# Optimization experiments

Measured on AMD Instinct MI355X. Metric: run time of the kernel, lower is better.

The kernel has to match this reference:

```python
import math
import jax
import jax.numpy as jnp
from jax import lax
import numpy as np

D_MODEL = 1024
BATCH = 16
SEQ = 256
DEPTH = 2
DEC_BATCH = 8
DEC_SEQ = 4096
PAST_LEN = 512

GRID_W = 64
N_EVEN = (DEPTH + 1) // 2
N_ODD = DEPTH // 2
EPS = 1e-6
NEG_INF = -1e30
QBLK = 128
ROPE_THETA = 10000.0

D_SSD = D_MODEL
SSD_HEADDIM = 64
SSD_HEADS = D_SSD // SSD_HEADDIM
SSD_GROUPS = 4
SSD_HPG = SSD_HEADS // SSD_GROUPS
SSD_STATE = 128
SSD_CHUNK = 128
D_CONV = 5
CONV_CH = D_SSD + 2 * SSD_GROUPS * SSD_STATE
D_POOL = D_MODEL
POOL_WINDOWS = (2, 4, 8, 16)
POOL_GROUP = D_POOL // len(POOL_WINDOWS)
IN_EVEN = D_SSD + CONV_CH + 2 * SSD_HEADS + 2 * D_POOL
DIFF_HEADS = 8
DIFF_HD = 64
W_DIFF = DIFF_HEADS * 2 * DIFF_HD
WIN_HEADS = 16
WIN_KV = 4
WIN_GROUP = WIN_HEADS // WIN_KV
WIN_HD = 64
WINDOW = 128
WIN_BLK = 128
W_WIN = WIN_HEADS * WIN_HD
IN_ODD = 4 * W_DIFF + 2 * W_WIN + 2 * WIN_KV * WIN_HD


def rmsnorm(x, g=None):
    xf = x.astype(jnp.float32)
    y = (xf * lax.rsqrt(jnp.mean(xf * xf, axis=-1, keepdims=True) + EPS)).astype(x.dtype)
    return y if g is None else y * g


def split_cols(u, sizes):
    offs = np.cumsum(sizes)[:-1].tolist()
    return jnp.split(u, offs, axis=-1)


def split_blocks(a, axis):
    t = a.shape[axis]
    a = a.reshape(a.shape[:axis] + (t // QBLK, QBLK) + a.shape[axis + 1:])
    return jnp.moveaxis(a, axis, 0)


def merge_blocks(a, axis):
    a = jnp.moveaxis(a, 0, axis)
    return a.reshape(a.shape[:axis] + (a.shape[axis] * a.shape[axis + 1],) + a.shape[axis + 2:])


def ada_mod(cvec, w, b):
    m = (jax.nn.silu(cvec) @ w + b)[:, None, :]
    return jnp.split(m, 3, axis=-1)


def modulated_norm(x, shift, scale):
    return rmsnorm(x) * (1 + scale) + shift


def axial_rope_tables(t_len, d):
    n_rows = t_len // GRID_W
    row = jnp.repeat(jnp.arange(n_rows), GRID_W).astype(jnp.float32)
    col = jnp.tile(jnp.arange(GRID_W), n_rows).astype(jnp.float32)
    nf = d // 4
    inv = ROPE_THETA ** (-jnp.arange(nf, dtype=jnp.float32) / nf)
    ang = jnp.stack([row[:, None] * inv, col[:, None] * inv], axis=1)
    return jnp.cos(ang), jnp.sin(ang)


def apply_axial_rope(x, cos, sin):
    nf = cos.shape[-1]
    shp = x.shape
    xr = x.reshape(shp[:-1] + (2, 2, nf))
    x1, x2 = xr[..., 0, :], xr[..., 1, :]
    c, s = cos.astype(x.dtype), sin.astype(x.dtype)
    out = jnp.stack([x1 * c - x2 * s, x2 * c + x1 * s], axis=-2)
    return out.reshape(shp)


def centred_dwconv(x, w, b):
    pad = D_CONV // 2
    y = lax.conv_general_dilated(x, w[:, None, :], window_strides=(1,), padding=[(pad, pad)],
                                 dimension_numbers=('NWC', 'WIO', 'NWC'),
                                 feature_group_count=x.shape[-1])
    return y + b


def ssd_scan(x, dt, A, Bm, Cm, h0):
    bsz, t_len = x.shape[:2]
    nc = t_len // SSD_CHUNK

    def chunk(a):
        return a.reshape((bsz, nc, SSD_CHUNK) + a.shape[2:])

    a = chunk(dt.astype(jnp.float32) * A.astype(jnp.float32))
    xdt = chunk(x * dt[..., None])
    Bc, Cc = chunk(Bm), chunk(Cm)
    a_cs = jnp.cumsum(a, axis=2)
    a_cs_t = jnp.moveaxis(a_cs, 2, -1)
    seg = a_cs_t[..., :, None] - a_cs_t[..., None, :]
    lower = jnp.tril(jnp.ones((SSD_CHUNK, SSD_CHUNK), dtype=bool))
    l_mat = jnp.exp(jnp.where(lower, seg, NEG_INF))
    cb = jnp.einsum('bclgn,bcsgn->bcgls', Cc, Bc)
    y_diag = jnp.einsum('bcgrls,bcsgrp->bclgrp', cb[:, :, :, None] * l_mat, xdt)
    decay_to_end = jnp.exp(a_cs[:, :, -1:] - a_cs)
    states = jnp.einsum('bclgn,bclgr,bclgrp->bcgrpn', Bc, decay_to_end, xdt)
    chunk_decay = jnp.exp(a_cs[:, :, -1])

    def step(h, inp):
        st, dec = inp
        return h * dec[..., None, None] + st, h

    h_final, h_prev = lax.scan(step, h0.astype(states.dtype),
                               (jnp.moveaxis(states, 1, 0), jnp.moveaxis(chunk_decay, 1, 0)))
    h_prev = jnp.moveaxis(h_prev, 0, 1)
    y_off = jnp.einsum('bclgn,bcgrpn,bclgr->bclgrp', Cc, h_prev, jnp.exp(a_cs))
    y = (y_diag + y_off).reshape(x.shape)
    return y.astype(x.dtype), h_final.astype(x.dtype)


def pool_mixer(xb, pool_w, pool_scale):
    bsz, t_len, _ = xb.shape
    ng = len(POOL_WINDOWS)
    xg = xb.reshape(bsz, t_len, ng, POOL_GROUP).astype(jnp.float32)
    cs = jnp.concatenate([jnp.zeros((bsz, 1, ng, POOL_GROUP), jnp.float32), jnp.cumsum(xg, axis=1)], axis=1)
    win = np.array(POOL_WINDOWS)
    left = win // 2
    right = win - 1 - left
    t = jnp.arange(t_len)
    lo = jnp.clip(t[None, :] - left[:, None], 0, t_len)
    hi = jnp.clip(t[None, :] + right[:, None] + 1, 0, t_len)
    gi = jnp.arange(ng)[:, None]
    s = cs[:, hi, gi] - cs[:, lo, gi]
    mean = s / (hi - lo).astype(jnp.float32)[None, :, :, None]
    pooled = (jnp.moveaxis(mean, 1, 2) - xg).astype(xb.dtype)
    y = jnp.einsum('btgc,gcd->btgd', pooled, pool_w).reshape(bsz, t_len, D_POOL)
    return y * pool_scale


def even_mixer(h, w_in, conv_w, conv_b, A_log, dt_bias, D_skip, norm_g, pool_w, pool_scale, w_out, h0_fwd, h0_bwd):
    bsz, t_len, _ = h.shape
    u = h @ w_in
    z_a, xbc, dt_raw, z_b, x_b = split_cols(u, [D_SSD, CONV_CH, 2 * SSD_HEADS, D_POOL, D_POOL])
    xbc = jax.nn.silu(centred_dwconv(xbc, conv_w, conv_b))
    xs, Bm, Cm = split_cols(xbc, [D_SSD, SSD_GROUPS * SSD_STATE, SSD_GROUPS * SSD_STATE])
    xs = xs.reshape(bsz, t_len, SSD_GROUPS, SSD_HPG, SSD_HEADDIM)
    Bm = Bm.reshape(bsz, t_len, SSD_GROUPS, SSD_STATE)
    Cm = Cm.reshape(bsz, t_len, SSD_GROUPS, SSD_STATE)
    dt = jax.nn.softplus(dt_raw.reshape(bsz, t_len, 2, SSD_GROUPS, SSD_HPG)
                         + dt_bias.reshape(2, SSD_GROUPS, SSD_HPG))
    A = -jnp.exp(A_log.reshape(2, SSD_GROUPS, SSD_HPG))

    def to_grp(s):
        return s.reshape(bsz, SSD_GROUPS, SSD_HPG, SSD_HEADDIM, SSD_STATE)

    def flip(a):
        return jnp.flip(a, axis=1)

    y_f, h_f = ssd_scan(xs, dt[:, :, 0], A[0], Bm, Cm, to_grp(h0_fwd))
    y_b, h_b = ssd_scan(flip(xs), flip(dt[:, :, 1]), A[1], flip(Bm), flip(Cm), to_grp(h0_bwd))
    y = y_f + flip(y_b) + xs * D_skip.reshape(SSD_GROUPS, SSD_HPG, 1)
    y_ssd = rmsnorm(y.reshape(bsz, t_len, D_SSD) * jax.nn.silu(z_a), norm_g)
    y_pool = pool_mixer(x_b, pool_w, pool_scale) * jax.nn.silu(z_b)
    out = jnp.concatenate([y_ssd, y_pool], axis=-1) @ w_out
    return (out,
            h_f.reshape(bsz, SSD_HEADS, SSD_HEADDIM, SSD_STATE),
            h_b.reshape(bsz, SSD_HEADS, SSD_HEADDIM, SSD_STATE))


def odd_project(h, w_in):
    bsz, t_len, _ = h.shape
    u = h @ w_in
    qc, kc, vc, zc, qd, kd, vd, zd = split_cols(
        u, [W_DIFF, W_DIFF, W_DIFF, W_DIFF, W_WIN, WIN_KV * WIN_HD, WIN_KV * WIN_HD, W_WIN])
    qc = qc.reshape(bsz, t_len, DIFF_HEADS, 2, DIFF_HD).transpose(0, 2, 3, 1, 4)
    kc = kc.reshape(bsz, t_len, DIFF_HEADS, 2, DIFF_HD).transpose(0, 2, 3, 1, 4)
    vc = vc.reshape(bsz, t_len, DIFF_HEADS, 2 * DIFF_HD).transpose(0, 2, 1, 3)
    qd = qd.reshape(bsz, t_len, WIN_KV, WIN_GROUP, WIN_HD).transpose(0, 2, 3, 1, 4)
    kd = kd.reshape(bsz, t_len, WIN_KV, WIN_HD).transpose(0, 2, 1, 3)
    vd = vd.reshape(bsz, t_len, WIN_KV, WIN_HD).transpose(0, 2, 1, 3)
    return qc, kc, vc, zc, qd, kd, vd, zd


def diff_lambda(lam_params, layer_idx):
    lam_init = 0.8 - 0.6 * math.exp(-0.3 * layer_idx)
    lq1, lk1, lq2, lk2 = lam_params[0], lam_params[1], lam_params[2], lam_params[3]
    lam = (jnp.exp(jnp.sum(lq1 * lk1).astype(jnp.float32))
           - jnp.exp(jnp.sum(lq2 * lk2).astype(jnp.float32)) + lam_init)
    return lam, lam_init


def diff_attention(q, k, v, lam):
    scale = DIFF_HD ** -0.5

    def block(qb):
        s = jnp.einsum('bhiqd,bhikd->bhiqk', qb, k).astype(jnp.float32) * scale
        p = jax.nn.softmax(s, axis=-1)
        attn = p[:, :, 0] - lam * p[:, :, 1]
        return jnp.einsum('bhqk,bhkv->bhqv', attn.astype(v.dtype), v)

    out = lax.map(block, split_blocks(q, axis=3))
    return merge_blocks(out, axis=2)


def sink_attention(q, k, v, sink):
    scale = WIN_HD ** -0.5
    sk = sink.astype(jnp.float32)[None, :, :, None, None]

    def block(qb):
        s = jnp.einsum('bkgqd,bkld->bkgql', qb, k).astype(jnp.float32) * scale
        logits = jnp.concatenate([s, jnp.broadcast_to(sk, s.shape[:-1] + (1,))], axis=-1)
        p = jax.nn.softmax(logits, axis=-1)[..., :-1]
        return jnp.einsum('bkgql,bkld->bkgqd', p.astype(v.dtype), v)

    out = lax.map(block, split_blocks(q, axis=3))
    return merge_blocks(out, axis=3)


def window_sink_attention(q, k, v, k_ctx, v_ctx, sink):
    t_len = q.shape[3]
    nb = t_len // WIN_BLK
    n_ctx = k_ctx.shape[2]
    scale = WIN_HD ** -0.5
    pad = ((0, 0), (0, 0), (WIN_BLK, WIN_BLK), (0, 0))
    k_pad = jnp.pad(k, pad)
    v_pad = jnp.pad(v, pad)
    sk = sink.astype(jnp.float32)[None, :, :, None, None]

    def block(i):
        start = i * WIN_BLK
        qb = lax.dynamic_slice_in_dim(q, start, WIN_BLK, axis=3)
        kw = lax.dynamic_slice_in_dim(k_pad, start, 3 * WIN_BLK, axis=2)
# ... rest of the reference not shown
```

## Files before the change

kernel.hip:

```cpp
#include <hip/hip_runtime.h>
#include <hip/hip_cooperative_groups.h>
#include <cstdio>
#include <cstdint>
namespace cg = cooperative_groups;

#define DI __device__ __forceinline__
#define LAS __attribute__((address_space(3)))
typedef unsigned short bf16_t;
typedef short bf16x8 __attribute__((ext_vector_type(8)));
typedef short s16x4 __attribute__((ext_vector_type(4)));
typedef float f32x2 __attribute__((ext_vector_type(2)));
typedef float f32x4 __attribute__((ext_vector_type(4)));
typedef float f32x16 __attribute__((ext_vector_type(16)));
typedef unsigned u32x2 __attribute__((ext_vector_type(2)));
typedef unsigned u32x4 __attribute__((ext_vector_type(4)));
typedef __bf16 bf16x2_t __attribute__((ext_vector_type(2)));
typedef LAS unsigned char* ldsp;

constexpr int DM = 1024;
constexpr int R_CTX = 4096, R_ALL = 36864;
constexpr int GRP_ROW0[2] = {0, 20480};
constexpr int GRP_ROWS[2] = {20480, 16384};
constexpr int MAXROWS = 20480;
constexpr int N_E = 5376;
constexpr int N_O = 6656;
constexpr float EPS = 1e-6f;
constexpr float C2 = 0.125f * 1.4426950408889634f;
constexpr float LOG2E = 1.4426950408889634f;

constexpr size_t MiB = 1u << 20;
constexpr size_t WS_MOD = 0;
constexpr size_t WS_ROPE = 256 * 1024;
constexpr size_t WS_LAM = 300 * 1024;
constexpr size_t WS_BIAS1 = 320 * 1024;
constexpr size_t WS_SSY = 600 * 1024;
constexpr size_t WS_SS1 = 700 * 1024;
constexpr size_t WS_WT_IN_E = 1 * MiB;
constexpr size_t WS_WT_OUT_E = 12 * MiB;
constexpr size_t WS_WT_IN_O = 16 * MiB;
constexpr size_t WS_WT_OUT_O = 29 * MiB;
constexpr size_t WS_WT_POOL = 33 * MiB;
constexpr size_t WS_CK = 34 * MiB;
constexpr size_t WS_CV = 42 * MiB;
constexpr size_t WS_WK = 50 * MiB;
constexpr size_t WS_WV = 52 * MiB;
constexpr size_t WS_DTRAW = 54 * MiB;
constexpr size_t WS_DTV = 57 * MiB;
constexpr size_t WS_ACS = 60 * MiB;
constexpr size_t WS_DECAY = 63 * MiB;
constexpr size_t WS_REGA = 64 * MiB;
constexpr size_t WS_X1B = 64 * MiB + 40 * MiB;
constexpr size_t WS_AOUT = 144 * MiB;
constexpr size_t WS_U = 224 * MiB;
constexpr size_t WS_XBCRAW = WS_U;
constexpr size_t WS_XBC = WS_U + 80 * MiB;
constexpr size_t WS_XB = WS_U + 160 * MiB;
constexpr size_t WS_POOLED = WS_U + 200 * MiB;
constexpr size_t WS_BAR = 484 * MiB;
constexpr size_t WS_END = 485 * MiB;

constexpr size_t OUT_X = 0;
constexpr size_t OUT_SSD_F = (size_t)R_ALL * DM;
constexpr size_t OUT_SSD_B = OUT_SSD_F + 16 * 16 * 64 * 128;
constexpr size_t OUT_DIFF_K = OUT_SSD_B + 16 * 16 * 64 * 128;
constexpr size_t OUT_DIFF_V = OUT_DIFF_K + 16 * 8 * 256 * 128;
constexpr size_t OUT_WIN_K = OUT_DIFF_V + 16 * 8 * 256 * 128;
constexpr size_t OUT_WIN_V = OUT_WIN_K + 16 * 4 * 256 * 64;
constexpr size_t OUT_END = OUT_WIN_V + 16 * 4 * 256 * 64;

constexpr int NTHREADS = 512, NWAVES = 8;
constexpr int LDS_BYTES = 160 * 1024;

DI float bf2f(bf16_t v) { return __uint_as_float((unsigned)v << 16); }
DI unsigned pk2(float lo, float hi) { f32x2 v = {lo, hi}; bf16x2_t b = __builtin_convertvector(v, bf16x2_t); return __builtin_bit_cast(unsigned, b); }
DI bf16_t f2bf(float f) { return (bf16_t)(pk2(f, 0.f) & 0xffffu); }
DI float lo_f(unsigned w) { return __uint_as_float(w << 16); }
DI float hi_f(unsigned w) { return __uint_as_float(w & 0xffff0000u); }
DI float silu_f(float x) { return x * __builtin_amdgcn_rcpf(1.f + __expf(-x)); }
DI void bar_lds() { asm volatile("s_waitcnt lgkmcnt(0)" ::: "memory"); __builtin_amdgcn_s_barrier(); asm volatile("" ::: "memory"); }
DI float shfl_idx(float v, int srclane) { return __uint_as_float((unsigned)__builtin_amdgcn_ds_bpermute(srclane << 2, (int)__float_as_uint(v))); }
DI float wave_sum(float v, int lane) {
#pragma unroll
    for (int o = 1; o < 64; o <<= 1) v += shfl_idx(v, lane ^ o);
    return v;
}
DI bf16x8 lds_ld128(ldsp p) { return *(const LAS bf16x8*)p; }
DI void lds_st128(ldsp p, u32x4 v) { *(LAS u32x4*)p = v; }
typedef short v4i16_t __attribute__((ext_vector_type(4)));
DI s16x4 lds_tr(ldsp p) { return __builtin_bit_cast(s16x4, __builtin_amdgcn_ds_read_tr16_b64_v4i16((LAS v4i16_t*)p)); }
DI bf16x8 cat8(s16x4 lo, s16x4 hi) { return __builtin_shufflevector(lo, hi, 0, 1, 2, 3, 4, 5, 6, 7); }
DI int crow(int reg, int h) { return (reg & 3) + 8 * (reg >> 2) + 4 * h; }
DI bf16x8 pack8(const f32x16& x, int s) {
    u32x4 p; p.x = pk2(x[8 * s], x[8 * s + 1]); p.y = pk2(x[8 * s + 2], x[8 * s + 3]); p.z = pk2(x[8 * s + 4], x[8 * s + 5]); p.w = pk2(x[8 * s + 6], x[8 * s + 7]);
    return __builtin_bit_cast(bf16x8, p);
}
#define MFMA32(a, b, c) __builtin_amdgcn_mfma_f32_32x32x16_bf16((a), (b), (c), 0, 0, 0)

struct RowInfo { int ctx, b, t, T, g; };
DI RowInfo rowinfo(int row) {
    RowInfo r;
    if (row < R_CTX) { r.ctx = 1; r.b = row >> 8; r.t = row & 255; r.T = 256; r.g = 8; }
    else { const int q = row - R_CTX; r.ctx = 0; r.b = q >> 12; r.t = q & 4095; r.T = 4096; r.g = r.b; }
    return r;
}
namespace pg8 {
#define PG8_LAS __attribute__((address_space(3)))
constexpr int BM = 256, BK = 64, HALF = 128, HTB = HALF * BK * 2  , STAGE_BYTES = 8 * HTB, NXCD = 8, WGM = 8;

__host__ __device__ __forceinline__ int lds_byte(int r, int c) { const int st = (r >> 4) * 2 + (c >> 5), rr = r & 15, cc = c & 31, ob = rr * 64 + cc * 2; return st * 1024 + (ob ^ (((ob >> 9) & 1) << 5)); }
__host__ __device__ __forceinline__ void stage_rc(int b, int& R, int& C) { const int st = b / 1024, sb = b % 1024, swz = sb ^ (((sb >> 9) & 1) << 5); R = (st >> 1) * 16 + swz / 64; C = (st & 1) * 32 + (swz % 64) / 2; }
__host__ __device__ __forceinline__ int perm32(int rho) { const int n = rho >> 4, i = rho & 15; return 8 * (i >> 2) + 4 * n + (i & 3); }

// ... 124 lines not shown
#undef PG8_SA
#undef PG8_SB
#undef PG8_STAGE
#undef PG8_LDA
#undef PG8_LDB
#undef PG8_MMA
#undef PG8_WAIT_V
#undef PG8_WAIT_L
#undef PG8_BAR
#undef PG8_SCHED
}
}

namespace epi {
using pg8::Unit; using pg8::HALF; using pg8::BM;

DI void store_bf16_tile(const f32x4 (&acc)[2][2][4][2], bf16_t* base, int ld, int row0, int col0) {
#pragma unroll
    for (int ai = 0; ai < 2; ++ai)
#pragma unroll
        for (int m = 0; m < 4; ++m) { bf16_t* rowp = base + (size_t)(row0 + ai * HALF + m * 16) * ld + col0;
#pragma unroll
            for (int bj = 0; bj < 2; ++bj) { const f32x4 v0 = acc[ai][bj][m][0], v1 = acc[ai][bj][m][1];
                u32x4 w; w.x = pk2(v0[0], v0[1]); w.y = pk2(v0[2], v0[3]); w.z = pk2(v1[0], v1[1]); w.w = pk2(v1[2], v1[3]);
                *(u32x4*)(rowp + bj * HALF) = w; } }
}

struct EpiE0 {
    static constexpr bool PERM = true, AFTER_DRAIN = false;
    bf16_t* zab; bf16_t* xbcraw; bf16_t* xb; float* dtraw;
    DI void operator()(const f32x4 (&acc)[2][2][4][2], const Unit& u, int wr, int wc, int fr, int fq) const {
        const int pn = u.pn, row0 = u.pm * BM + wr * 64 + fr;
        bf16_t* base; int ld, colt;
        if (pn < 4) { base = zab; ld = 2048; colt = pn * 256; }
        else if (pn < 12) { base = xbcraw; ld = 2048; colt = (pn - 4) * 256; }
        else if (pn < 16) { base = zab; ld = 2048; colt = 1024 + (pn - 12) * 256; }
        else if (pn < 20) { base = xb; ld = 1024; colt = (pn - 16) * 256; }
        else {
            if (wc == 0) {
#pragma unroll
                for (int ai = 0; ai < 2; ++ai)
#pragma unroll
                    for (int m = 0; m < 4; ++m) { float* p = dtraw + (size_t)(row0 + ai * HALF + m * 16) * 32 + 8 * fq;
                        *(f32x4*)p = acc[ai][0][m][0]; *(f32x4*)(p + 4) = acc[ai][0][m][1]; }
            }
            return;
        }
        store_bf16_tile(acc, base, ld, row0, colt + wc * 32 + 8 * fq);
    }
};
struct EpiO {
    static constexpr bool PERM = true, AFTER_DRAIN = false;
    bf16_t* u1; const float* rope; int grow0;
    DI void operator()(const f32x4 (&acc)[2][2][4][2], const Unit& u, int wr, int wc, int fr_, int fq_) const {
        int lane; asm volatile("v_mbcnt_lo_u32_b32 %0, -1, 0\n\tv_mbcnt_hi_u32_b32 %0, -1, %0" : "=v"(lane));
        const int fr = lane & 15, fq = lane >> 4;
        const int gr0 = grow0 + u.pm * BM, pn = u.pn;
        const bool rot = gr0 >= R_CTX && (pn < 8 || (pn >= 16 && pn <= 20));
        const int rl0 = u.pm * BM + wr * 64 + fr, col0 = pn * 256 + wc * 32 + 8 * fq;
        if (!rot) { store_bf16_tile(acc, u1, N_O, rl0, col0); return; }
        const int axis = wc & 1;
        const bool upper = lane >= 32;
        const float sgn = upper ? 1.f : -1.f;
#pragma unroll
        for (int ai = 0; ai < 2; ++ai)
#pragma unroll
            for (int m = 0; m < 4; ++m) {
                const int rl = rl0 + ai * HALF + m * 16;
                const int t = (grow0 + rl - R_CTX) & 4095, pos = axis ? (t & 63) : (t >> 6);
                const float* cp = rope + pos * 16 + 8 * (fq & 1);
                const f32x4 c0 = *(const f32x4*)cp, c1 = *(const f32x4*)(cp + 4), s0 = *(const f32x4*)(cp + 1024) * sgn, s1 = *(const f32x4*)(cp + 1028) * sgn;
                bf16_t* rowp = u1 + (size_t)rl * N_O + col0;
#pragma unroll
                for (int bj = 0; bj < 2; ++bj) {
                    f32x4 o[2];
#pragma unroll
                    for (int n = 0; n < 2; ++n) { const f32x4 own = acc[ai][bj][m][n]; f32x4 par;
#pragma unroll
                        for (int q = 0; q < 4; ++q) { auto rr = __builtin_amdgcn_permlane32_swap(__float_as_uint(own[q]), __float_as_uint(own[q]), false, false); par[q] = __uint_as_float(upper ? rr[0] : rr[1]); }
                        o[n] = own * (n ? c1 : c0) + par * (n ? s1 : s0); }
                    u32x4 w; w.x = pk2(o[0][0], o[0][1]); w.y = pk2(o[0][2], o[0][3]); w.z = pk2(o[1][0], o[1][1]); w.w = pk2(o[1][2], o[1][3]);
                    *(u32x4*)(rowp + bj * HALF) = w;
                }
            }
    }
};
struct EpiPool {
    static constexpr bool PERM = true, AFTER_DRAIN = false;
    bf16_t* aout; const bf16_t* zab; const float* ssy;
    DI void operator()(const f32x4 (&acc)[2][2][4][2], const Unit& u, int wr, int wc, int fr_, int fq_) const {
        int lane; asm volatile("v_mbcnt_lo_u32_b32 %0, -1, 0\n\tv_mbcnt_hi_u32_b32 %0, -1, %0" : "=v"(lane));
        const int fr = lane & 15, fq = lane >> 4;
        const int row0 = u.pm * BM + wr * 64 + fr, col0 = u.pn * 256 + wc * 32 + 8 * fq;
#pragma unroll
        for (int ai = 0; ai < 2; ++ai)
#pragma unroll
            for (int m = 0; m < 4; ++m) { const size_t r = (size_t)(row0 + ai * HALF + m * 16); const float irs = sqrtf(ssy[r] * (1.f / 1024.f) + EPS);
#pragma unroll
                for (int bj = 0; bj < 2; ++bj) {
                    const size_t off = r * 2048 + 1024 + col0 + bj * HALF;
                    const u32x4 z = *(const u32x4*)(zab + off);
                    const f32x4 v0 = acc[ai][bj][m][0] * irs, v1 = acc[ai][bj][m][1] * irs;
                    u32x4 w; w.x = pk2(v0[0] * silu_f(lo_f(z.x)), v0[1] * silu_f(hi_f(z.x))); w.y = pk2(v0[2] * silu_f(lo_f(z.y)), v0[3] * silu_f(hi_f(z.y)));
                    w.z = pk2(v1[0] * silu_f(lo_f(z.z)), v1[1] * silu_f(hi_f(z.z))); w.w = pk2(v1[2] * silu_f(lo_f(z.w)), v1[3] * silu_f(hi_f(z.w)));
                    *(u32x4*)(aout + off) = w;
                    asm volatile("" ::: "memory"); } }
    }
};
template <bool L0>
struct EpiRes {
    static constexpr bool PERM = true, AFTER_DRAIN = false;
    const float* xp; const float* xs;
    float* out;
    const float* modl;
    int grow0;
    const float* ssy;
    bf16_t* x1b;
    bf16_t* x2b;
    DI void operator()(const f32x4 (&acc)[2][2][4][2], const Unit& u, int wr, int wc, int fr_, int fq_) const {
        int lane; asm volatile("v_mbcnt_lo_u32_b32 %0, -1, 0\n\tv_mbcnt_hi_u32_b32 %0, -1, %0" : "=v"(lane));
        const int fr = lane & 15, fq = lane >> 4;
        const int gr0 = grow0 + u.pm * BM;
        const int g = gr0 < R_CTX ? 8 : ((gr0 - R_CTX) >> 12);
        const float* gate = modl + g * 3072 + 2048;
        const int col0 = u.pn * 256 + wc * 32 + 8 * fq, rl = wr * 64 + fr;
        f32x4 gv[2][2];
#pragma unroll
        for (int bj = 0; bj < 2; ++bj) { gv[bj][0] = *(const f32x4*)(gate + col0 + bj * HALF); gv[bj][1] = *(const f32x4*)(gate + col0 + bj * HALF + 4); }
#pragma unroll
        for (int ai = 0; ai < 2; ++ai)
#pragma unroll
            for (int m = 0; m < 4; ++m) { const int rt = rl + ai * HALF + m * 16; const size_t loff = (size_t)(u.pm * BM + rt) * DM + col0;
                float rs = 1.f; if (L0) rs = rsqrtf(ssy[u.pm * BM + rt] * (1.f / 1024.f) + EPS);
#pragma unroll
                for (int bj = 0; bj < 2; ++bj) {
// ... 448 lines not shown
}
DI void phase_cachecopy(Frame& F) {
    const bf16_t* u1 = (const bf16_t*)(F.ws + WS_U);
    const int gt = F.bid * NTHREADS + F.tid, NT = F.G * NTHREADS;
    for (int it = gt; it < R_CTX * 320; it += NT) {
        const int row = it / 320, ch = it - row * 320, b = row >> 8, t = row & 255;
        int col; float* o;
        if (ch < 128) { col = 1024 + ch * 8; o = F.out + OUT_DIFF_K + ((size_t)(b * 8 + (ch >> 4)) * 256 + t) * 128 + (ch & 15) * 8; }
        else if (ch < 256) { const int c2 = ch - 128; col = 2048 + c2 * 8; o = F.out + OUT_DIFF_V + ((size_t)(b * 8 + (c2 >> 4)) * 256 + t) * 128 + (c2 & 15) * 8; }
        else if (ch < 288) { const int c2 = ch - 256; col = 5120 + c2 * 8; o = F.out + OUT_WIN_K + ((size_t)(b * 4 + (c2 >> 3)) * 256 + t) * 64 + (c2 & 7) * 8; }
        else { const int c2 = ch - 288; col = 5376 + c2 * 8; o = F.out + OUT_WIN_V + ((size_t)(b * 4 + (c2 >> 3)) * 256 + t) * 64 + (c2 & 7) * 8; }
        const u32x4 v = *(const u32x4*)(u1 + (size_t)row * N_O + col);
        *(f32x4*)o = (f32x4){lo_f(v.x), hi_f(v.x), lo_f(v.y), hi_f(v.y)}; *(f32x4*)(o + 4) = (f32x4){lo_f(v.z), hi_f(v.z), lo_f(v.w), hi_f(v.w)};
    }
}

struct AttnSeg { unsigned k, v; int ldk, ldv, nt; };
struct AttnEpi { unsigned aout, z; float lam, oml; };

#ifndef ATT_LEAD
#define ATT_LEAD(w) ((w) < 4)
#endif
#ifndef ATT_PRIO
#define ATT_PRIO 0
#endif
constexpr float ATT_THR = 8.f;
#ifndef ATT_ROT
#define ATT_ROT(qb) ((2 * (qb)) % 72)
#endif
#ifndef ATT_LA
#define ATT_LA 4
#endif
#ifndef ATT_VD
#define ATT_VD 1
#endif
DI void glds16(const void* gsrc, unsigned lds_dst) { unsigned keep;
    asm volatile("s_mov_b32 %0, m0\n\ts_mov_b32 m0, %2\n\ts_nop 0\n\tglobal_load_lds_dwordx4 %1, off\n\ts_mov_b32 m0, %0" : "=&s"(keep) : "v"(gsrc), "s"(lds_dst) : "memory"); }
template <int DV, bool WIN> DI void attn_epilogue(Frame& F, f32x16 (&O)[DV / 32], float lsum, float m, float sink_l2, const AttnEpi E);
template <int DV, int KSLOTS, bool WIN, int PM = 0, bool QPRE = false>
DI void attn_unit(Frame& F, const unsigned qoff, const AttnSeg s0, const AttnSeg s1, int qpos0, int kpos1, bool maskwin, float sink_l2, const AttnEpi E, const int rot, u32x4 (&qpre)[4], const unsigned qnext, const bool more) {
    constexpr int LA = ATT_LA, KR = LA, VR = LA + 1;
    constexpr int KIMG = 8192, KSTAGE = KSLOTS * KIMG, VROW = DV * 2, VSTAGE = 64 * VROW, VBASE = KR * KSTAGE, NDV = DV / 32;
    static_assert(VBASE + VR * VSTAGE <= LDS_BYTES - 8192, "attention rings exceed LDS");
    constexpr int VD = ATT_VD;
    constexpr int VP = VSTAGE / 8192, OPS = KSLOTS + VP;
    int lane; asm volatile("v_mbcnt_lo_u32_b32 %0, -1, 0\n\tv_mbcnt_hi_u32_b32 %0, -1, %0" : "=v"(lane));
    const int wave = F.wave, slot = wave & 1, qb = wave >> 1;
    const int h = lane >> 5, r32 = lane & 31, i16 = lane & 15, qq = i16 >> 2, pp = i16 & 3, blk = (lane >> 4) & 1;
    const int NT = PM == 7 ? (s0.nt + s1.nt) / 2 : s0.nt + s1.nt;
    const unsigned lds0 = (unsigned)(uintptr_t)F.lds;
    const int dk_row = 8 * wave + (lane >> 3), dk_col = (((lane & 7) ^ ((dk_row >> 1) & 7)) * 8);
    const int dv_row = DV == 128 ? 4 * wave + (lane >> 4) : 8 * wave + (lane >> 3);
    const int dv_col = DV == 128 ? (((((lane & 15) >> 2) ^ (dv_row & 3)) * 32) + (lane & 3) * 8) : (((((lane & 7) >> 2) ^ ((dv_row >> 1) & 1)) * 32) + (lane & 3) * 8);
#define ATT_DMA(tt0, ks_, vs_) do { int tr_ = (tt0) + rot; tr_ = tr_ >= NT ? tr_ - NT : tr_; const bool in0 = tr_ < s0.nt; const int ldk_ = in0 ? s0.ldk : s1.ldk, ldv_ = in0 ? s0.ldv : s1.ldv; const int tl = in0 ? tr_ : tr_ - s0.nt; \
        const char* kb_ = (const char*)F.ws + (in0 ? s0.k : s1.k) + (size_t)tl * 128 * ldk_; const char* vb_ = (const char*)F.ws + (in0 ? s0.v : s1.v) + (size_t)tl * 128 * ldv_; \
        const unsigned ko_ = (unsigned)(dk_row * ldk_ + dk_col) * 2u; \
        _Pragma("unroll") for (int s_ = 0; s_ < KSLOTS; ++s_) glds16(kb_ + ko_ + s_ * 128, (unsigned)__builtin_amdgcn_readfirstlane((int)(lds0 + (ks_) * KSTAGE + s_ * KIMG + wave * 1024))); \
        const unsigned vo_ = (unsigned)(dv_row * ldv_ + dv_col) * 2u; \
        _Pragma("unroll") for (int j_ = 0; j_ < VP; ++j_) glds16(vb_ + (size_t)j_ * 64 * ldv_ + vo_, (unsigned)__builtin_amdgcn_readfirstlane((int)(lds0 + VBASE + (vs_) * VSTAGE + (wave + 8 * j_) * 1024))); } while (0)
#define ATT_VMWAIT(n) do { if ((n) == 8) asm volatile("s_waitcnt vmcnt(8)" ::: "memory"); else if ((n) == 6) asm volatile("s_waitcnt vmcnt(6)" ::: "memory"); else if ((n) == 4) asm volatile("s_waitcnt vmcnt(4)" ::: "memory"); else if ((n) == 3) asm volatile("s_waitcnt vmcnt(3)" ::: "memory"); else if ((n) == 2) asm volatile("s_waitcnt vmcnt(2)" ::: "memory"); else if ((n) == 1) asm volatile("s_waitcnt vmcnt(1)" ::: "memory"); else { static_assert(true, ""); asm volatile("s_waitcnt vmcnt(0)" ::: "memory"); } } while (0)
    int kro[4];
#pragma unroll
    for (int d0 = 0; d0 < 4; ++d0) kro[d0] = r32 * 128 + ((((2 * d0 + h) ^ ((r32 >> 1) & 7))) << 4);
    int vro[NDV];
#pragma unroll
    for (int d = 0; d < NDV; ++d) vro[d] = (4 * h + qq) * VROW + ((d ^ (DV == 128 ? qq : (qq >> 1))) * 64) + blk * 32 + pp * 8;
#define ATT_QK(P0, P1, ks_) do { const ldsp kimg_ = F.lds + (ks_) * KSTAGE + (KSLOTS == 2 ? slot * KIMG : 0); bf16x8 kf_[8]; \
        _Pragma("unroll") for (int d0 = 0; d0 < 4; ++d0) { kf_[2 * d0] = lds_ld128(kimg_ + kro[d0]); kf_[2 * d0 + 1] = lds_ld128(kimg_ + kro[d0] + 4096); } \
        __builtin_amdgcn_sched_barrier(0); \
        P0 = MFMA32(kf_[0], qv[0], negm); P1 = MFMA32(kf_[1], qv[0], negm); \
        _Pragma("unroll") for (int d0 = 1; d0 < 4; ++d0) { P0 = MFMA32(kf_[2 * d0], qv[d0], P0); P1 = MFMA32(kf_[2 * d0 + 1], qv[d0], P1); } \
        __builtin_amdgcn_sched_barrier(0); } while (0)
#pragma unroll
    for (int t = 0; t < LA; ++t) ATT_DMA(t, t, t);
    bf16x8 qv[4];
    { const bf16_t* qp = (const bf16_t*)(F.ws + qoff) + (size_t)(qb * 32 + r32) * N_O + slot * 64 + 8 * h;
#pragma unroll
      for (int d0 = 0; d0 < 4; ++d0) { const u32x4 v = QPRE ? qpre[d0] : *(const u32x4*)(qp + 16 * d0); u32x4 o;
          o.x = pk2(lo_f(v.x) * C2, hi_f(v.x) * C2); o.y = pk2(lo_f(v.y) * C2, hi_f(v.y) * C2); o.z = pk2(lo_f(v.z) * C2, hi_f(v.z) * C2); o.w = pk2(lo_f(v.w) * C2, hi_f(v.w) * C2);
          qv[d0] = __builtin_bit_cast(bf16x8, o); } }
    ATT_VMWAIT((LA - 2) * OPS);
    bar_lds();
    f32x16 O[NDV];
#pragma unroll
    for (int d = 0; d < NDV; ++d)
#pragma unroll
        for (int i = 0; i < 16; ++i) O[d][i] = 0.f;
    float m = 0.f, lsum = 0.f;
    f32x16 negm;
#pragma unroll
    for (int i = 0; i < 16; ++i) negm[i] = 0.f;
    const int qpos = qpos0 + qb * 32 + r32;
    f32x16 pC0, pC1;
    ATT_QK(pC0, pC1, 0);
    {
        float rm = fmaxf(pC0[0], pC1[0]);
#pragma unroll
        for (int i = 1; i < 16; ++i) asm("v_max3_f32 %0, %0, %1, %2" : "+v"(rm) : "v"(pC0[i]), "v"(pC1[i]));
        { auto rr = __builtin_amdgcn_permlane32_swap(__float_as_uint(rm), __float_as_uint(rm), false, false); rm = fmaxf(__uint_as_float(rr[0]), __uint_as_float(rr[1])); }
        m = rm;
#pragma unroll
        for (int i = 0; i < 16; ++i) { pC0[i] = __builtin_amdgcn_exp2f(pC0[i] - rm); pC1[i] = __builtin_amdgcn_exp2f(pC1[i] - rm); negm[i] = -rm; }
    }
    bar_lds();
    int ks1 = 1 % KR, ksI = 0, vs0 = 0, vsI = LA % VR;
    for (int tt = 0; tt < NT; ++tt) {
        f32x16 pN0, pN1;
// ... 131 lines not shown
#pragma unroll
                for (int i = 0; i < 16; ++i) { const float v = O[d][i] * inv - X[(d * 32 + crow(i, h)) * 32 + r32]; O[d][i] = v; ss += v * v; }
            { auto rr = __builtin_amdgcn_permlane32_swap(__float_as_uint(ss), __float_as_uint(ss), false, false); ss = __uint_as_float(rr[0]) + __uint_as_float(rr[1]); }
            const float rstd = rsqrtf(ss * (1.f / 128.f) + EPS) * E.oml;
#pragma unroll
            for (int d = 0; d < NDV; ++d)
#pragma unroll
                for (int q4 = 0; q4 < 4; ++q4)
                    *(LAS f32x4*)(Y + (qb * 32 + r32) * 132 + d * 32 + 8 * q4 + 4 * h) = (f32x4){O[d][4 * q4] * rstd, O[d][4 * q4 + 1] * rstd, O[d][4 * q4 + 2] * rstd, O[d][4 * q4 + 3] * rstd};
        }
        bar_lds();
    } else {
#pragma unroll
        for (int d = 0; d < NDV; ++d)
#pragma unroll
            for (int q4 = 0; q4 < 4; ++q4)
                *(LAS f32x4*)(Y + (qb * 32 + r32) * 132 + slot * 64 + d * 32 + 8 * q4 + 4 * h) = (f32x4){O[d][4 * q4] * inv, O[d][4 * q4 + 1] * inv, O[d][4 * q4 + 2] * inv, O[d][4 * q4 + 3] * inv};
        bar_lds();
    }
#pragma unroll
    for (int k = 0; k < 4; ++k) {
        const int it = tid + 512 * k, q = it >> 4, cc = it & 15;
        const f32x4 y0 = *(const LAS f32x4*)(Y + q * 132 + cc * 8), y1 = *(const LAS f32x4*)(Y + q * 132 + cc * 8 + 4);
        f32x4 g0 = {1.f, 1.f, 1.f, 1.f}, g1 = g0;
        if (!WIN) { g0 = *(const f32x4*)(F.p.in[I_OSUBG] + cc * 8); g1 = *(const f32x4*)(F.p.in[I_OSUBG] + cc * 8 + 4); }
        const u32x4 z = zpre[k];
        u32x4 o; o.x = pk2(y0.x * g0.x * silu_f(lo_f(z.x)), y0.y * g0.y * silu_f(hi_f(z.x))); o.y = pk2(y0.z * g0.z * silu_f(lo_f(z.y)), y0.w * g0.w * silu_f(hi_f(z.y)));
        o.z = pk2(y1.x * g1.x * silu_f(lo_f(z.z)), y1.y * g1.y * silu_f(hi_f(z.z))); o.w = pk2(y1.z * g1.z * silu_f(lo_f(z.w)), y1.w * g1.w * silu_f(hi_f(z.w)));
        *(u32x4*)((bf16_t*)(F.ws + E.aout) + (size_t)q * 2048 + cc * 8) = o;
    }
    bar_lds();
}

template <int PM = 0, int ONLY = 0>
DI void phase_attn(Frame& F, int grp) {
    const float lam = ((const float*)(F.ws + WS_LAM))[0], oml = ((const float*)(F.ws + WS_LAM))[1];
    const unsigned lat0 = grp == 0 ? R_CTX : 0;
    constexpr unsigned UB = (unsigned)WS_U, AB = (unsigned)WS_AOUT;
    const int NU = 1024 + (grp == 0 ? 256 : 0);
    u32x4 qpre[4];
    const size_t qlane = (size_t)((F.wave >> 1) * 32 + (F.lane & 31)) * N_O + (F.wave & 1) * 64 + 8 * (F.lane >> 5);
    if (ONLY == 0 || ONLY == 1) {
    auto qoff_c = [&](int u) { if (u < 1024) { const int x = u & 7, qb = (u >> 3) & 31, bh = (u >> 8) * 8 + x, bl = bh >> 3, hh = bh & 7; return UB + ((lat0 + bl * 4096 + qb * 128) * N_O + hh * 128) * 2; }
                               const int c = u - 1024, b = c >> 4, hh = (c >> 1) & 7, qb = c & 1; return UB + ((unsigned)(b * 256 + qb * 128) * N_O + hh * 128) * 2; };
    if (F.bid < NU) { const bf16_t* qn = (const bf16_t*)(F.ws + qoff_c(F.bid)) + qlane;
#pragma unroll
        for (int d0 = 0; d0 < 4; ++d0) qpre[d0] = *(const u32x4*)(qn + 16 * d0); }
    for (int u = F.bid; u < NU; u += F.G) {
        AttnSeg s0, s1; AttnEpi E; unsigned q0; int rot;
        if (u < 1024) {
            const int x = u & 7, qb = (u >> 3) & 31, bh = (u >> 8) * 8 + x, bl = bh >> 3, hh = bh & 7, b = grp * 4 + bl;
            const unsigned ls = lat0 + bl * 4096; q0 = qb * 128;
            s0 = AttnSeg{(unsigned)WS_CK + (unsigned)(b * 8 + hh) * 512 * 128 * 2, (unsigned)WS_CV + (unsigned)(b * 8 + hh) * 512 * 128 * 2, 128, 128, 8};
            s1 = AttnSeg{UB + (ls * N_O + 1024 + hh * 128) * 2, UB + (ls * N_O + 2048 + hh * 128) * 2, N_O, N_O, 64};
            E = AttnEpi{AB + ((ls + q0) * 2048 + hh * 128) * 2, UB + ((ls + q0) * N_O + 3072 + hh * 128) * 2, lam, oml};
            rot = ATT_ROT(qb);
        } else {
            const int c = u - 1024, b = c >> 4, hh = (c >> 1) & 7, qb = c & 1; const unsigned ls = b * 256; q0 = qb * 128;
            s0 = AttnSeg{UB, UB, N_O, N_O, 0};
            s1 = AttnSeg{UB + (ls * N_O + 1024 + hh * 128) * 2, UB + (ls * N_O + 2048 + hh * 128) * 2, N_O, N_O, 4};
            E = AttnEpi{AB + ((ls + q0) * 2048 + hh * 128) * 2, UB + ((ls + q0) * N_O + 3072 + hh * 128) * 2, lam, oml};
            rot = 0;
        }
        const bool more = u + F.G < NU;
        attn_unit<128, 2, false, PM, true>(F, qoff_c(u), s0, s1, (int)q0, 0, false, 0.f, E, rot, qpre, more ? qoff_c(u + F.G) : 0u, more);
    } }
    if (ONLY == 0 || ONLY == 2) {
    auto qoff_w = [&](int u) { if (u < 1024) { const int x = u & 7, qb = (u >> 3) & 31, combo = (u >> 8) * 8 + x, bl = combo >> 3, kv = (combo >> 1) & 3, gp = combo & 1; return UB + ((lat0 + bl * 4096 + qb * 128) * N_O + 4096 + (kv * 4 + 2 * gp) * 64) * 2; }
                               const int c = u - 1024, b = c >> 4, kv = (c >> 2) & 3, gp = (c >> 1) & 1, qb = c & 1; return UB + ((unsigned)(b * 256 + qb * 128) * N_O + 4096 + (kv * 4 + 2 * gp) * 64) * 2; };
    if (F.bid < NU) { const bf16_t* qn = (const bf16_t*)(F.ws + qoff_w(F.bid)) + qlane;
#pragma unroll
        for (int d0 = 0; d0 < 4; ++d0) qpre[d0] = *(const u32x4*)(qn + 16 * d0); }
    for (int u = F.bid; u < NU; u += F.G) {
        AttnSeg s0, s1; AttnEpi E; int q0, ks, hd0; bool mw;
        if (u < 1024) {
            const int x = u & 7, qb = (u >> 3) & 31, combo = (u >> 8) * 8 + x, bl = combo >> 3, kv = (combo >> 1) & 3, gp = combo & 1, b = grp * 4 + bl;
            const unsigned ls = lat0 + bl * 4096; q0 = qb * 128; hd0 = kv * 4 + 2 * gp;
            ks = max(0, q0 - 128); const int ke = min(4096, q0 + 256);
            s0 = AttnSeg{(unsigned)WS_WK + (unsigned)(b * 4 + kv) * 512 * 64 * 2, (unsigned)WS_WV + (unsigned)(b * 4 + kv) * 512 * 64 * 2, 64, 64, 8};
            s1 = AttnSeg{UB + ((ls + ks) * N_O + 5120 + kv * 64) * 2, UB + ((ls + ks) * N_O + 5376 + kv * 64) * 2, N_O, N_O, (ke - ks) >> 6};
            E = AttnEpi{AB + ((ls + q0) * 2048 + 1024 + hd0 * 64) * 2, UB + ((ls + q0) * N_O + 5632 + hd0 * 64) * 2, 0.f, 0.f};
            mw = true;
        } else {
            const int c = u - 1024, b = c >> 4, kv = (c >> 2) & 3, gp = (c >> 1) & 1, qb = c & 1; const unsigned ls = b * 256; q0 = qb * 128; hd0 = kv * 4 + 2 * gp; ks = 0;
            s0 = AttnSeg{UB, UB, N_O, N_O, 0};
            s1 = AttnSeg{UB + (ls * N_O + 5120 + kv * 64) * 2, UB + (ls * N_O + 5376 + kv * 64) * 2, N_O, N_O, 4};
            E = AttnEpi{AB + ((ls + q0) * 2048 + 1024 + hd0 * 64) * 2, UB + ((ls + q0) * N_O + 5632 + hd0 * 64) * 2, 0.f, 0.f};
            mw = false;
        }
        const float sk = F.p.in[I_OSINK][hd0 + (F.wave & 1)] * LOG2E;
        const bool more = u + F.G < NU;
        attn_unit<64, 1, true, PM, true>(F, qoff_w(u), s0, s1, q0, ks, mw, sk, E, 0, qpre, more ? qoff_w(u + F.G) : 0u, more);
    } }
}

DI void phase_final(Frame& F, int grp) {
    const int row0 = GRP_ROW0[grp], rows = GRP_ROWS[grp];
    const int gw = F.bid * NWAVES + F.wave, NGW = F.G * NWAVES;
    const float* ng = F.p.in[I_FNORMG];
    const bf16_t* x2b = (const bf16_t*)(F.ws + WS_REGA);
    for (int rl = gw; rl < rows; rl += 2 * NGW) {
        f32x4 v[2][4]; float s[2];
#pragma unroll
        for (int q = 0; q < 2; ++q) { const u32x2* xr = (const u32x2*)(x2b + (size_t)min(rl + q * NGW, rows - 1) * DM) + F.lane;
#pragma unroll
            for (int j = 0; j < 4; ++j) { const u32x2 w = xr[64 * j]; v[q][j] = (f32x4){lo_f(w.x), hi_f(w.x), lo_f(w.y), hi_f(w.y)}; } }
#pragma unroll
        for (int q = 0; q < 2; ++q) { float t = 0.f;
#pragma unroll
            for (int j = 0; j < 4; ++j) t += (v[q][j].x * v[q][j].x + v[q][j].y * v[q][j].y) + (v[q][j].z * v[q][j].z + v[q][j].w * v[q][j].w);
            s[q] = t; }
#pragma unroll
        for (int o = 1; o < 64; o <<= 1) { s[0] += shfl_idx(s[0], F.lane ^ o); s[1] += shfl_idx(s[1], F.lane ^ o); }
#pragma unroll
        for (int q = 0; q < 2; ++q) { if (rl + q * NGW >= rows) continue;
            const float rstd = rsqrtf(s[q] * (1.f / DM) + EPS);
            f32x4* xr = (f32x4*)(F.out + OUT_X + (size_t)(row0 + rl + q * NGW) * DM) + F.lane;
#pragma unroll
            for (int j = 0; j < 4; ++j) { const f32x4 g = *((const f32x4*)ng + F.lane + 64 * j); xr[64 * j] = v[q][j] * rstd * g; } }
    }
}
#define RLX_AGENT __ATOMIC_RELAXED, __HIP_MEMORY_SCOPE_AGENT
#define XB_TMO      128
#define XB_XCNT(j)  (256  + 64 * (j))
#define XB_XSUB(j)  (1280 + 64 * (j))
#define XB_XGEN(j)  (2304 + 64 * (j))
#define XB_TOP      3328
#define XB_TOPGEN   3392
#define XCD_BAR_WORDS 3456
#define XB_SPIN_CAP (1u << 18)

__device__ __forceinline__ unsigned xb_ld(unsigned* p)              { return __hip_atomic_load(p, __ATOMIC_RELAXED, __HIP_MEMORY_SCOPE_AGENT); }
__device__ __forceinline__ unsigned xb_add(unsigned* p, unsigned v) { return __hip_atomic_fetch_add(p, v, __ATOMIC_RELAXED, __HIP_MEMORY_SCOPE_AGENT); }
// ... 43 lines not shown
            if (og + 1u == (tg + 1u) * nx) xb_add(&bar[XB_TOPGEN], 1u);
            else XB_SPIN(xb_ld(&bar[XB_TOPGEN]) == tg, bar);
            __builtin_amdgcn_fence(__ATOMIC_ACQUIRE, "agent");
            xb_add(&bar[XB_XGEN(b.x)], 1u);
            asm volatile("s_waitcnt vmcnt(0)" ::: "memory");
        } else {
            XB_SPIN(xb_ld(&bar[XB_XGEN(b.x)]) == gen, bar);
            __builtin_amdgcn_fence(__ATOMIC_ACQUIRE, "agent");
            asm volatile("s_waitcnt vmcnt(0)" ::: "memory");
        }
    }
    __syncthreads();
}

constexpr int NPHG = 13;
constexpr int NPH = 1 + 2 * NPHG;

DI Frame relaunder(const Frame& F0) {
    int ln; asm volatile("v_mbcnt_lo_u32_b32 %0, -1, 0\n\tv_mbcnt_hi_u32_b32 %0, -1, %0" : "=v"(ln));
    int b = F0.bid, G = F0.G, wv = F0.wave; size_t z0 = 0, z1 = 0; asm volatile("" : "+s"(b), "+s"(G), "+s"(z0), "+s"(z1), "+s"(wv));
    float* o = F0.p.out + z0; unsigned char* w = F0.p.ws + z1;
    return Frame{F0.lds, wv * 64 + ln, ln, wv, G, b, F0.p, o, w, F0.probe};
}
DI void run_phase(const Frame& F0, int ph) {
#ifndef PHMASK
#define PHMASK 0xFFFF
#endif
#define PHON(k) ((PHMASK >> (k)) & 1)
    if (ph == 0) { if (PHON(14)) { Frame F = relaunder(F0); phase_p0(F); } return; }
    const int grp = (ph - 1) / NPHG, k = (ph - 1) % NPHG;
    const int row0 = GRP_ROW0[grp], rows = GRP_ROWS[grp];
        switch (k) {
    case 0: if (PHON(0)) { Frame F = relaunder(F0); phase_modnorm(F, grp, 0); } break;
    case 1: if (PHON(1)) { Frame F = relaunder(F0); { pg8::Gemm g{(const bf16_t*)(F.ws + WS_REGA), (const bf16_t*)(F.ws + WS_WT_IN_E), rows, N_E, 1024, 1024, 0};
              pg8::StaticOrder S; S.init(rows, N_E, F.G, F.bid);
              epi::EpiE0 E{(bf16_t*)(F.out + OUT_X + (size_t)row0 * DM), (bf16_t*)(F.ws + WS_XBCRAW), (bf16_t*)(F.ws + WS_XB), (float*)(F.ws + WS_DTRAW)};
              pg8::gemm_phase<epi::EpiE0, pg8::StaticOrder, true, true>(F.lds, g, S, E, F.tid); } } break;
    case 2: if (PHON(2)) { Frame F = relaunder(F0); phase_conv(F, grp); } break;
    case 3: if (PHON(3)) { Frame F = relaunder(F0); phase_states(F, grp); } break;
    case 4: if (PHON(4)) { Frame F = relaunder(F0); phase_scan(F, grp); } break;
    case 5: if (PHON(5)) { Frame F = relaunder(F0); phase_y(F, grp); } break;
    case 6: if (PHON(6)) { Frame F = relaunder(F0); {
              pg8::Gemm g{(const bf16_t*)(F.ws + WS_POOLED), (const bf16_t*)(F.ws + WS_WT_POOL), rows, 1024, 256, 1024, 256};
              pg8::StaticOrder S; S.init(rows, 1024, F.G, F.bid);
              epi::EpiPool E{(bf16_t*)(F.ws + WS_AOUT), (const bf16_t*)(F.out + OUT_X + (size_t)row0 * DM), (const float*)(F.ws + WS_SSY)};
              pg8::gemm_phase<epi::EpiPool, pg8::StaticOrder, true, true>(F.lds, g, S, E, F.tid); } } break;
    case 7: if (PHON(7)) { Frame F = relaunder(F0); { pg8::Gemm g{(const bf16_t*)(F.ws + WS_AOUT), (const bf16_t*)(F.ws + WS_WT_OUT_E), rows, 1024, 2048, 2048, 0};
              pg8::StaticOrder S; S.init(rows, 1024, F.G, F.bid);
              epi::EpiRes<true> E{F.p.in[I_XP], F.p.in[I_XS], nullptr, (const float*)(F.ws + WS_MOD), row0, (const float*)(F.ws + WS_SSY), (bf16_t*)(F.ws + WS_X1B), nullptr};
              pg8::gemm_phase<epi::EpiRes<true>, pg8::StaticOrder, true, true>(F.lds, g, S, E, F.tid); } } break;
    case 8: if (PHON(8)) { Frame F = relaunder(F0); phase_modnorm(F, grp, 1); } break;
    case 9: if (PHON(9)) { Frame F = relaunder(F0); { pg8::Gemm g{(const bf16_t*)(F.ws + WS_REGA), (const bf16_t*)(F.ws + WS_WT_IN_O), rows, N_O, 1024, 1024, 0};
              pg8::StaticOrder S; S.init(rows, N_O, F.G, F.bid);
              epi::EpiO E{(bf16_t*)(F.ws + WS_U), (const float*)(F.ws + WS_ROPE), row0};
              pg8::gemm_phase<epi::EpiO, pg8::StaticOrder, true, true>(F.lds, g, S, E, F.tid); } } break;
    case 10: if (PHON(10)) { Frame F = relaunder(F0); if (grp == 0) phase_cachecopy(F); phase_attn(F, grp); } break;
    case 11: if (PHON(11)) { Frame F = relaunder(F0); { pg8::Gemm g{(const bf16_t*)(F.ws + WS_AOUT), (const bf16_t*)(F.ws + WS_WT_OUT_O), rows, 1024, 2048, 2048, 0};
               pg8::StaticOrder S; S.init(rows, 1024, F.G, F.bid);
               epi::EpiRes<false> E{nullptr, nullptr, F.out + OUT_X, (const float*)(F.ws + WS_MOD) + 9 * 3072, row0, nullptr, (bf16_t*)(F.ws + WS_X1B), (bf16_t*)(F.ws + WS_REGA)};
               pg8::gemm_phase<epi::EpiRes<false>, pg8::StaticOrder, true, true>(F.lds, g, S, E, F.tid); } } break;
    default: if (PHON(12)) { Frame F = relaunder(F0); phase_final(F, grp); } break;
    }
}

__global__ void __launch_bounds__(NTHREADS, 2) mega_fwd(Params p) {
    extern __shared__ __attribute__((aligned(16))) unsigned char lds_raw[];
    cg::grid_group grid = cg::this_grid();
    const int wave_ = __builtin_amdgcn_readfirstlane((int)threadIdx.x >> 6);
    volatile LAS unsigned* bst = (volatile LAS unsigned*)((ldsp)lds_raw + LDS_BYTES - 256);
    if (threadIdx.x < 2) bst[threadIdx.x] = 0u;
    __syncthreads();
    XcdBarrier bar = xcd_barrier_post((unsigned*)(p.ws + WS_BAR), bst);
    for (int ph = p.ph_lo; ph < p.ph_hi; ++ph) {
        int lane_; asm volatile("v_mbcnt_lo_u32_b32 %0, -1, 0\n\tv_mbcnt_hi_u32_b32 %0, -1, %0" : "=v"(lane_));
        Frame F{(ldsp)lds_raw, wave_ * 64 + lane_, lane_, wave_, (int)gridDim.x, (int)blockIdx.x, p, p.out, p.ws, 0};
#ifdef ATT_PROBE
#ifndef ATT_PM
#define ATT_PM 0
#endif
        if (ph > 0 && (ph - 1) % NPHG == 10) { Frame Fp = relaunder(F); phase_attn<ATT_PM, ATT_PROBE>(Fp, (ph - 1) / NPHG); xcd_barrier(bar); }
#endif
#ifdef DUP_MASK
        if (ph > 0 && ((DUP_MASK >> ((ph - 1) % NPHG)) & 1)) { Frame Fp{F.lds, F.tid, F.lane, F.wave, F.G, F.bid, F.p, F.out, F.ws, 1}; run_phase(Fp, ph); xcd_barrier(bar); }
#endif
        run_phase(F, ph);
        if (ph + 1 < p.ph_hi) { if (ph == 0) grid.sync(); else xcd_barrier(bar); }
    }
}

#ifndef MK_MULTI
#define MK_MULTI 0
#endif
extern "C" void kernel_launch(void* const* d_in, const int* in_sizes, int n_in, void* d_out, int out_size, void* d_ws, size_t ws_size, hipStream_t stream) {
    static int grid = 0;
    if (grid == 0) {
        if (n_in != 28 || (size_t)out_size != OUT_END || ws_size < WS_END) { fprintf(stderr, "kernel_launch: unexpected sizes n_in %d out %d ws %zu\n", n_in, out_size, ws_size); grid = -1; return; }
        int dev = 0, cus = 0, per_cu = 0;
        hipGetDevice(&dev); hipDeviceGetAttribute(&cus, hipDeviceAttributeMultiprocessorCount, dev);
        if (hipFuncSetAttribute((const void*)mega_fwd, hipFuncAttributeMaxDynamicSharedMemorySize, LDS_BYTES) != hipSuccess) { fprintf(stderr, "kernel_launch: hipFuncSetAttribute failed\n"); grid = -1; return; }
        if (hipOccupancyMaxActiveBlocksPerMultiprocessor(&per_cu, (const void*)mega_fwd, NTHREADS, LDS_BYTES) != hipSuccess || per_cu < 1) { fprintf(stderr, "kernel_launch: occupancy query failed (%d)\n", per_cu); (void)hipGetLastError(); per_cu = 1; }
        grid = cus * (per_cu > 1 ? 1 : per_cu);
        if (grid > 256) grid = 256;
    }
    if (grid < 0) return;
    if (hipMemsetAsync((char*)d_ws + WS_BAR, 0, 16384, stream) != hipSuccess) { fprintf(stderr, "kernel_launch: memset failed\n"); return; }
    Params p{};
    for (int i = 0; i < 28; ++i) p.in[i] = (const float*)d_in[i];
// ... 11 lines not shown
```

Measured before the change: 3.352 ms.

## Write latent attention K/V into compact head-major buffers from the projection epilogue

The odd-layer input-projection epilogue now writes latent-token keys and values for the differential and windowed attention heads into separate per-(batch, head) contiguous buffers, instead of leaving them interleaved in the wide projection output. The attention phase's latent segment then DMAs K/V with a row stride of 128 or 64 elements rather than the full projection width, which should improve cache and TLB locality of the attention loads. The cost is extra workspace, more address arithmetic in the epilogue, and a new tile-index mask for one attention variant whose purpose is not obvious from the code shown.

After: 3.312 ms. About the same (-1.2%).

```diff
diff --git a/kernel.hip b/kernel.hip
--- a/kernel.hip
+++ b/kernel.hip
@@ -57,7 +57,11 @@
 constexpr size_t WS_XB = WS_U + 160 * MiB;
 constexpr size_t WS_POOLED = WS_U + 200 * MiB;
 constexpr size_t WS_BAR = 484 * MiB;
-constexpr size_t WS_END = 485 * MiB;
+constexpr size_t WS_KC = 485 * MiB;
+constexpr size_t WS_VC = 517 * MiB;
+constexpr size_t WS_KD = 549 * MiB;
+constexpr size_t WS_VD = 557 * MiB;
+constexpr size_t WS_END = 565 * MiB;
 
 constexpr size_t OUT_X = 0;
 constexpr size_t OUT_SSD_F = (size_t)R_ALL * DM;
@@ -288,13 +292,33 @@
 struct EpiO {
     static constexpr bool PERM = true, AFTER_DRAIN = false;
     bf16_t* u1; const float* rope; int grow0;
+    bf16_t* kc; bf16_t* vc; bf16_t* kd; bf16_t* vd;
     DI void operator()(const f32x4 (&acc)[2][2][4][2], const Unit& u, int wr, int wc, int fr_, int fq_) const {
         int lane; asm volatile("v_mbcnt_lo_u32_b32 %0, -1, 0\n\tv_mbcnt_hi_u32_b32 %0, -1, %0" : "=v"(lane));
         const int fr = lane & 15, fq = lane >> 4;
         const int gr0 = grow0 + u.pm * BM, pn = u.pn;
-        const bool rot = gr0 >= R_CTX && (pn < 8 || (pn >= 16 && pn <= 20));
+        const bool latent = gr0 >= R_CTX;
+        const bool rot = latent && (pn < 8 || (pn >= 16 && pn <= 20));
         const int rl0 = u.pm * BM + wr * 64 + fr, col0 = pn * 256 + wc * 32 + 8 * fq;
-        if (!rot) { store_bf16_tile(acc, u1, N_O, rl0, col0); return; }
+        bf16_t* pb[2]; int rs;
+        if (latent && ((pn >= 4 && pn < 12) || pn == 20 || pn == 21)) {
+            const int lrow0 = gr0 - R_CTX, bl = (lrow0 >> 12) & 3, t0 = (lrow0 & 4095) + wr * 64 + fr;
+            if (pn < 12) { bf16_t* cb = pn < 8 ? kc : vc; const int hh0 = 2 * (pn & 3); rs = 128;
+                pb[0] = cb + ((size_t)((bl * 8 + hh0) * 4096 + t0)) * 128 + wc * 32 + 8 * fq; pb[1] = pb[0] + (size_t)4096 * 128; }
+            else { bf16_t* cb = pn == 20 ? kd : vd; rs = 64;
+                pb[0] = cb + ((size_t)((bl * 4 + (wc >> 1)) * 4096 + t0)) * 64 + (wc & 1) * 32 + 8 * fq; pb[1] = pb[0] + (size_t)2 * 4096 * 64; }
+        } else { pb[0] = u1 + (size_t)rl0 * N_O + col0; pb[1] = pb[0] + HALF; rs = N_O; }
+        if (!rot) {
+#pragma unroll
+            for (int ai = 0; ai < 2; ++ai)
+#pragma unroll
+                for (int m = 0; m < 4; ++m)
+#pragma unroll
+                    for (int bj = 0; bj < 2; ++bj) { const f32x4 v0 = acc[ai][bj][m][0], v1 = acc[ai][bj][m][1];
+                        u32x4 w; w.x = pk2(v0[0], v0[1]); w.y = pk2(v0[2], v0[3]); w.z = pk2(v1[0], v1[1]); w.w = pk2(v1[2], v1[3]);
+                        *(u32x4*)(pb[bj] + (size_t)(ai * HALF + m * 16) * rs) = w; }
+            return;
+        }
         const int axis = wc & 1;
         const bool upper = lane >= 32;
         const float sgn = upper ? 1.f : -1.f;
@@ -306,7 +330,6 @@
                 const int t = (grow0 + rl - R_CTX) & 4095, pos = axis ? (t & 63) : (t >> 6);
                 const float* cp = rope + pos * 16 + 8 * (fq & 1);
                 const f32x4 c0 = *(const f32x4*)cp, c1 = *(const f32x4*)(cp + 4), s0 = *(const f32x4*)(cp + 1024) * sgn, s1 = *(const f32x4*)(cp + 1028) * sgn;
-                bf16_t* rowp = u1 + (size_t)rl * N_O + col0;
 #pragma unroll
                 for (int bj = 0; bj < 2; ++bj) {
                     f32x4 o[2];
@@ -316,7 +339,7 @@
                         for (int q = 0; q < 4; ++q) { auto rr = __builtin_amdgcn_permlane32_swap(__float_as_uint(own[q]), __float_as_uint(own[q]), false, false); par[q] = __uint_as_float(upper ? rr[0] : rr[1]); }
                         o[n] = own * (n ? c1 : c0) + par * (n ? s1 : s0); }
                     u32x4 w; w.x = pk2(o[0][0], o[0][1]); w.y = pk2(o[0][2], o[0][3]); w.z = pk2(o[1][0], o[1][1]); w.w = pk2(o[1][2], o[1][3]);
-                    *(u32x4*)(rowp + bj * HALF) = w;
+                    *(u32x4*)(pb[bj] + (size_t)(ai * HALF + m * 16) * rs) = w;
                 }
             }
     }
@@ -871,7 +894,7 @@
     const int dk_row = 8 * wave + (lane >> 3), dk_col = (((lane & 7) ^ ((dk_row >> 1) & 7)) * 8);
     const int dv_row = DV == 128 ? 4 * wave + (lane >> 4) : 8 * wave + (lane >> 3);
     const int dv_col = DV == 128 ? (((((lane & 15) >> 2) ^ (dv_row & 3)) * 32) + (lane & 3) * 8) : (((((lane & 7) >> 2) ^ ((dv_row >> 1) & 1)) * 32) + (lane & 3) * 8);
-#define ATT_DMA(tt0, ks_, vs_) do { int tr_ = (tt0) + rot; tr_ = tr_ >= NT ? tr_ - NT : tr_; const bool in0 = tr_ < s0.nt; const int ldk_ = in0 ? s0.ldk : s1.ldk, ldv_ = in0 ? s0.ldv : s1.ldv; const int tl = in0 ? tr_ : tr_ - s0.nt; \
+#define ATT_DMA(tt0, ks_, vs_) do { int tr_ = (tt0) + rot; tr_ = tr_ >= NT ? tr_ - NT : tr_; if (PM == 8) tr_ &= 7; const bool in0 = tr_ < s0.nt; const int ldk_ = in0 ? s0.ldk : s1.ldk, ldv_ = in0 ? s0.ldv : s1.ldv; const int tl = in0 ? tr_ : tr_ - s0.nt; \
         const char* kb_ = (const char*)F.ws + (in0 ? s0.k : s1.k) + (size_t)tl * 128 * ldk_; const char* vb_ = (const char*)F.ws + (in0 ? s0.v : s1.v) + (size_t)tl * 128 * ldv_; \
         const unsigned ko_ = (unsigned)(dk_row * ldk_ + dk_col) * 2u; \
         _Pragma("unroll") for (int s_ = 0; s_ < KSLOTS; ++s_) glds16(kb_ + ko_ + s_ * 128, (unsigned)__builtin_amdgcn_readfirstlane((int)(lds0 + (ks_) * KSTAGE + s_ * KIMG + wave * 1024))); \
@@ -1109,7 +1132,7 @@
             const int x = u & 7, qb = (u >> 3) & 31, bh = (u >> 8) * 8 + x, bl = bh >> 3, hh = bh & 7, b = grp * 4 + bl;
             const unsigned ls = lat0 + bl * 4096; q0 = qb * 128;
             s0 = AttnSeg{(unsigned)WS_CK + (unsigned)(b * 8 + hh) * 512 * 128 * 2, (unsigned)WS_CV + (unsigned)(b * 8 + hh) * 512 * 128 * 2, 128, 128, 8};
-            s1 = AttnSeg{UB + (ls * N_O + 1024 + hh * 128) * 2, UB + (ls * N_O + 2048 + hh * 128) * 2, N_O, N_O, 64};
+            s1 = AttnSeg{(unsigned)WS_KC + (unsigned)(bl * 8 + hh) * 4096 * 128 * 2, (unsigned)WS_VC + (unsigned)(bl * 8 + hh) * 4096 * 128 * 2, 128, 128, 64};
             E = AttnEpi{AB + ((ls + q0) * 2048 + hh * 128) * 2, UB + ((ls + q0) * N_O + 3072 + hh * 128) * 2, lam, oml};
             rot = ATT_ROT(qb);
         } else {
@@ -1135,7 +1158,7 @@
             const unsigned ls = lat0 + bl * 4096; q0 = qb * 128; hd0 = kv * 4 + 2 * gp;
             ks = max(0, q0 - 128); const int ke = min(4096, q0 + 256);
             s0 = AttnSeg{(unsigned)WS_WK + (unsigned)(b * 4 + kv) * 512 * 64 * 2, (unsigned)WS_WV + (unsigned)(b * 4 + kv) * 512 * 64 * 2, 64, 64, 8};
-            s1 = AttnSeg{UB + ((ls + ks) * N_O + 5120 + kv * 64) * 2, UB + ((ls + ks) * N_O + 5376 + kv * 64) * 2, N_O, N_O, (ke - ks) >> 6};
+            s1 = AttnSeg{(unsigned)WS_KD + (unsigned)((bl * 4 + kv) * 4096 + ks) * 64 * 2, (unsigned)WS_VD + (unsigned)((bl * 4 + kv) * 4096 + ks) * 64 * 2, 64, 64, (ke - ks) >> 6};
             E = AttnEpi{AB + ((ls + q0) * 2048 + 1024 + hd0 * 64) * 2, UB + ((ls + q0) * N_O + 5632 + hd0 * 64) * 2, 0.f, 0.f};
             mw = true;
         } else {
@@ -1285,7 +1308,7 @@
     case 8: if (PHON(8)) { Frame F = relaunder(F0); phase_modnorm(F, grp, 1); } break;
     case 9: if (PHON(9)) { Frame F = relaunder(F0); { pg8::Gemm g{(const bf16_t*)(F.ws + WS_REGA), (const bf16_t*)(F.ws + WS_WT_IN_O), rows, N_O, 1024, 1024, 0};
               pg8::StaticOrder S; S.init(rows, N_O, F.G, F.bid);
-              epi::EpiO E{(bf16_t*)(F.ws + WS_U), (const float*)(F.ws + WS_ROPE), row0};
+              epi::EpiO E{(bf16_t*)(F.ws + WS_U), (const float*)(F.ws + WS_ROPE), row0, (bf16_t*)(F.ws + WS_KC), (bf16_t*)(F.ws + WS_VC), (bf16_t*)(F.ws + WS_KD), (bf16_t*)(F.ws + WS_VD)};
               pg8::gemm_phase<epi::EpiO, pg8::StaticOrder, true, true>(F.lds, g, S, E, F.tid); } } break;
     case 10: if (PHON(10)) { Frame F = relaunder(F0); if (grp == 0) phase_cachecopy(F); phase_attn(F, grp); } break;
     case 11: if (PHON(11)) { Frame F = relaunder(F0); { pg8::Gemm g{(const bf16_t*)(F.ws + WS_AOUT), (const bf16_t*)(F.ws + WS_WT_OUT_O), rows, 1024, 2048, 2048, 0};
```
